# Optimization experiments

Measured on AMD Instinct MI355X. Metric: run time of the kernel, lower is better.

Reference implementation:

```python
import math
import jax, jax.numpy as jnp
from jax import lax

D_MODEL = 1024
BATCH = 4
SEQ = 8192
DEPTH = 2

N_MIXERS = 2
N_A_LAYERS = (DEPTH + 1) // 2
N_B_LAYERS = DEPTH // 2
DA_HEADS = 8
DA_HEAD_DIM = 64
DA_V_DIM = 2 * DA_HEAD_DIM
Q_BLOCK = 128
REL_BUCKETS = 32
REL_MAX_EXACT = REL_BUCKETS // 2
REL_MAX_DIST = 128
SGU_CHUNK = 128
SGU_WIDTH = D_MODEL
SGU_GROUPS = 8
SGU_GROUP_DIM = SGU_WIDTH // SGU_GROUPS
D_FF = 2816
N_MOD = 9
EPS = 1e-6
NEG_INF = -1e30


def rms_norm(x, g):
    x32 = x.astype(jnp.float32)
    y = x32 * lax.rsqrt(jnp.mean(x32 * x32, axis=-1, keepdims=True) + EPS)
    return (y * g.astype(jnp.float32)).astype(x.dtype)


def layer_norm(x, g, b):
    x32 = x.astype(jnp.float32)
    mu = jnp.mean(x32, axis=-1, keepdims=True)
    xc = x32 - mu
    y = xc * lax.rsqrt(jnp.mean(xc * xc, axis=-1, keepdims=True) + EPS)
    return (y * g.astype(jnp.float32) + b.astype(jnp.float32)).astype(x.dtype)


def modulate(h, shift, scale):
    return h * (1.0 + scale[:, None, :]) + shift[:, None, :]


def swiglu(h, wg, wu, wd):
    return (jax.nn.silu(h @ wg) * (h @ wu)) @ wd


def t5_bucket(rel):
    n = jnp.maximum(rel, 0)
    nf = jnp.maximum(n, 1).astype(jnp.float32)
    large = REL_MAX_EXACT + (jnp.log(nf / REL_MAX_EXACT) / math.log(REL_MAX_DIST / REL_MAX_EXACT)
                             * (REL_BUCKETS - REL_MAX_EXACT)).astype(jnp.int32)
    large = jnp.minimum(large, REL_BUCKETS - 1)
    return jnp.where(n < REL_MAX_EXACT, n, large)


def diff_attention(h, w_qkv, q_g, k_g, lq1, lk1, lq2, lk2, subln_g, w_o, rel_bias, lambda_init):
    B, S, _ = h.shape
    q, k, v = jnp.split(h @ w_qkv, 3, axis=-1)
    q = rms_norm(q.reshape(B, S, DA_HEADS, 2, DA_HEAD_DIM), q_g)
    k = rms_norm(k.reshape(B, S, DA_HEADS, 2, DA_HEAD_DIM), k_g)
    v32 = v.reshape(B, S, DA_HEADS, DA_V_DIM).astype(jnp.float32)
    k32 = k.astype(jnp.float32)
    f32 = jnp.float32
    lam = (jnp.exp(jnp.sum(lq1.astype(f32) * lk1.astype(f32)))
           - jnp.exp(jnp.sum(lq2.astype(f32) * lk2.astype(f32))) + lambda_init)
    scale = 1.0 / math.sqrt(DA_HEAD_DIM)
    nb = S // Q_BLOCK
    qb = q.reshape(B, nb, Q_BLOCK, DA_HEADS, 2, DA_HEAD_DIM).transpose(1, 0, 2, 3, 4, 5)
    k_pos = jnp.arange(S, dtype=jnp.int32)
    table = rel_bias.astype(f32)

    def block(args):
        q_blk, bi = args
        q_pos = bi * Q_BLOCK + jnp.arange(Q_BLOCK, dtype=jnp.int32)
        rel = q_pos[:, None] - k_pos[None, :]
        bias = jnp.where((rel >= 0)[..., None], table[t5_bucket(rel)], NEG_INF)
        bias = bias.transpose(2, 0, 1)
        logits = jnp.einsum('bqhcd,bkhcd->bhcqk', q_blk.astype(f32), k32) * scale + bias[None, :, None]
        p = jax.nn.softmax(logits, axis=-1)
        attn = p[:, :, 0] - lam * p[:, :, 1]
        o = jnp.einsum('bhqk,bkhe->bqhe', attn, v32)
        o = rms_norm(o, subln_g) * (1.0 - lambda_init)
        return o.reshape(B, Q_BLOCK, DA_HEADS * DA_V_DIM).astype(h.dtype)

    out = lax.map(block, (qb, jnp.arange(nb, dtype=jnp.int32)))
    out = out.transpose(1, 0, 2, 3).reshape(B, S, DA_HEADS * DA_V_DIM)
    return out @ w_o


def spatial_gating(h, w_in, ln_g, ln_b, w_s, b_s, w_out):
    B, S, _ = h.shape
    z = jax.nn.gelu(h @ w_in, approximate=False)
    u, v = jnp.split(z, 2, axis=-1)
    v = layer_norm(v, ln_g, ln_b)
    nc = S // SGU_CHUNK
    v = v.reshape(B, nc, SGU_CHUNK, SGU_GROUPS, SGU_GROUP_DIM)
    causal = jnp.tril(jnp.ones((SGU_CHUNK, SGU_CHUNK), dtype=w_s.dtype))
    mixed = jnp.einsum('gts,bnsgc->bntgc', w_s * causal, v) + b_s.T[:, :, None]
    gated = u * mixed.reshape(B, S, SGU_WIDTH)
    return gated @ w_out


def _normal(k, shape, std):
    return jax.random.normal(k, shape, jnp.float32) * std


def setup_inputs(seed: int = 0) -> dict:
    key = jax.random.key(seed)
    ks = jax.random.split(key, 32)
    D, F = D_MODEL, D_FF
    gain = lambda k, shape: 1.0 + _normal(k, shape, 0.1)
    return {
        'x': _normal(ks[0], (BATCH, SEQ, D), 1.0),
        'c': _normal(ks[1], (BATCH, D), 1.0),
        'rel_bias': _normal(ks[2], (REL_BUCKETS, DA_HEADS), 0.5),
        'ada_w': _normal(ks[3], (DEPTH, D, N_MOD * D), 0.5 * D ** -0.5),
        'ada_b': _normal(ks[4], (DEPTH, N_MOD * D), 0.02),
        'ln_ffn1': gain(ks[5], (DEPTH, D)),
        'ffn1_wg': _normal(ks[6], (DEPTH, D, F), D ** -0.5),
        'ffn1_wu': _normal(ks[7], (DEPTH, D, F), D ** -0.5),
        'ffn1_wd': _normal(ks[8], (DEPTH, F, D), F ** -0.5),
        'ln_mix': gain(ks[9], (DEPTH, D)),
        'ln_ffn2': gain(ks[10], (DEPTH, D)),
        'ffn2_wg': _normal(ks[11], (DEPTH, D, F), D ** -0.5),
        'ffn2_wu': _normal(ks[12], (DEPTH, D, F), D ** -0.5),
        'ffn2_wd': _normal(ks[13], (DEPTH, F, D), F ** -0.5),
        'ln_out': gain(ks[14], (DEPTH, D)),
        'attn_w_qkv': _normal(ks[15], (N_A_LAYERS, D, 3 * D), D ** -0.5),
        'attn_q_norm': gain(ks[16], (N_A_LAYERS, DA_HEAD_DIM)),
        'attn_k_norm': gain(ks[17], (N_A_LAYERS, DA_HEAD_DIM)),
        'attn_lq1': _normal(ks[18], (N_A_LAYERS, DA_HEAD_DIM), 0.1),
        'attn_lk1': _normal(ks[19], (N_A_LAYERS, DA_HEAD_DIM), 0.1),
        'attn_lq2': _normal(ks[20], (N_A_LAYERS, DA_HEAD_DIM), 0.1),
        'attn_lk2': _normal(ks[21], (N_A_LAYERS, DA_HEAD_DIM), 0.1),
        'attn_subln': gain(ks[22], (N_A_LAYERS, DA_V_DIM)),
        'attn_w_o': _normal(ks[23], (N_A_LAYERS, D, D), D ** -0.5),
        'sgu_w_in': _normal(ks[24], (N_B_LAYERS, D, 2 * SGU_WIDTH), D ** -0.5),
        'sgu_ln_g': gain(ks[25], (N_B_LAYERS, SGU_WIDTH)),
        'sgu_ln_b': _normal(ks[26], (N_B_LAYERS, SGU_WIDTH), 0.02),
        'sgu_w_s': _normal(ks[27], (N_B_LAYERS, SGU_GROUPS, SGU_CHUNK, SGU_CHUNK), SGU_CHUNK ** -0.5),
        'sgu_b_s': gain(ks[28], (N_B_LAYERS, SGU_GROUPS, SGU_CHUNK)),
        'sgu_w_out': _normal(ks[29], (N_B_LAYERS, SGU_WIDTH, D), SGU_WIDTH ** -0.5),
    }


def reference(x, c, rel_bias, ada_w, ada_b, ln_ffn1, ffn1_wg, ffn1_wu, ffn1_wd, ln_mix,
              ln_ffn2, ffn2_wg, ffn2_wu, ffn2_wd, ln_out, attn_w_qkv, attn_q_norm, attn_k_norm,
              attn_lq1, attn_lk1, attn_lq2, attn_lk2, attn_subln, attn_w_o, sgu_w_in, sgu_ln_g,
              sgu_ln_b, sgu_w_s, sgu_b_s, sgu_w_out):
    c_act = jax.nn.silu(c)
    for i in range(DEPTH):
        mod = c_act @ ada_w[i] + ada_b[i]
        sh1, sc1, g1, sh2, sc2, g2, sh3, sc3, g3 = jnp.split(mod, N_MOD, axis=-1)
        h = modulate(rms_norm(x, ln_ffn1[i]), sh1, sc1)
        x = x + 0.5 * g1[:, None, :] * swiglu(h, ffn1_wg[i], ffn1_wu[i], ffn1_wd[i])
        h = modulate(rms_norm(x, ln_mix[i]), sh2, sc2)
        j = i // N_MIXERS
        if i % N_MIXERS == 0:
            lambda_init = 0.8 - 0.6 * math.exp(-0.3 * i)
            mix = diff_attention(h, attn_w_qkv[j], attn_q_norm[j], attn_k_norm[j], attn_lq1[j],
                                 attn_lk1[j], attn_lq2[j], attn_lk2[j], attn_subln[j], attn_w_o[j],
                                 rel_bias, lambda_init)
        else:
            mix = spatial_gating(h, sgu_w_in[j], sgu_ln_g[j], sgu_ln_b[j], sgu_w_s[j], sgu_b_s[j],
                                 sgu_w_out[j])
        x = x + g2[:, None, :] * mix
        h = modulate(rms_norm(x, ln_ffn2[i]), sh3, sc3)
        x = x + 0.5 * g3[:, None, :] * swiglu(h, ffn2_wg[i], ffn2_wu[i], ffn2_wd[i])
        x = rms_norm(x, ln_out[i])
    return x
```

## Files before the change

kernel.hip:

```cpp
#include <hip/hip_runtime.h>
#include <hip/hip_cooperative_groups.h>
#include <cstdio>
#include <cstdint>
#include <cmath>
namespace cg = cooperative_groups;
template <int MASK> __device__ __forceinline__ float xadd(float v) {
    if constexpr (MASK == 32) { auto rr = __builtin_amdgcn_permlane32_swap(__float_as_uint(v), __float_as_uint(v), false, false); return __uint_as_float(rr[0]) + __uint_as_float(rr[1]); }
    else return v + __uint_as_float((unsigned)__builtin_amdgcn_ds_swizzle((int)__float_as_uint(v), (MASK << 10) | 0x1f));
}
template <int MASK> __device__ __forceinline__ float xmax(float v) {
    if constexpr (MASK == 32) { auto rr = __builtin_amdgcn_permlane32_swap(__float_as_uint(v), __float_as_uint(v), false, false); return fmaxf(__uint_as_float(rr[0]), __uint_as_float(rr[1])); }
    else return fmaxf(v, __uint_as_float((unsigned)__builtin_amdgcn_ds_swizzle((int)__float_as_uint(v), (MASK << 10) | 0x1f)));
}
__device__ __forceinline__ float wave_sum(float v) { v = xadd<1>(v); v = xadd<2>(v); v = xadd<4>(v); v = xadd<8>(v); v = xadd<16>(v); return xadd<32>(v); }
__device__ __forceinline__ float wave_max(float v) { v = xmax<1>(v); v = xmax<2>(v); v = xmax<4>(v); v = xmax<8>(v); v = xmax<16>(v); return xmax<32>(v); }
__device__ __forceinline__ int opaque_tid() { int t = threadIdx.x; asm volatile("" : "+v"(t)); return t; }
namespace pg8 {
#define PG8_LAS __attribute__((address_space(3)))
typedef unsigned short bf16_t;
typedef short bf16x8 __attribute__((ext_vector_type(8)));
typedef float f32x4 __attribute__((ext_vector_type(4)));
typedef unsigned u32x4 __attribute__((ext_vector_type(4)));
constexpr int BM = 256, BK = 64, HALF = 128, HTB = HALF * BK * 2  , STAGE_BYTES = 8 * HTB, NXCD = 8, WGM = 8;

// ... 235 lines not shown
        PG8_WAIT_V(6); PG8_BAR;
    } else {
        PG8_STAGE(PG8_SB(0, 0), cB, voffB); PG8_STAGE(PG8_SA(0, 0), cA, voffA); PG8_STAGE(PG8_SB(0, 1), cB + hstep, voffB); PG8_STAGE(PG8_SA(0, 1), cA + hstep, voffA);
        if (wr == 1) PG8_BAR;
        PG8_WAIT_V(4); PG8_BAR;
        PG8_STAGE(PG8_SB(1, 0), cB + kstep, voffB); PG8_STAGE(PG8_SA(1, 0), cA + kstep, voffA); PG8_STAGE(PG8_SB(1, 1), cB + hstep + kstep, voffB);
        PG8_WAIT_V(6); PG8_BAR;
    }
    for (;;) {
        const bool has_next = S.next(ui + 1, nxt);
        const char* nA = has_next ? (const char*)g.A + (size_t)nxt.pm * tstep : cA; const char* nB = has_next ? (const char*)g.Bt + (size_t)nxt.pn * tstep : cB;
        for (int t = 0; t < nt; t += 2) {
            const bool last = (t == nt - 2);
            const char* a1 = cA + (size_t)(t + 1) * kstep;
            const char* a2 = last ? nA : cA + (size_t)(t + 2) * kstep; const char* b2 = last ? nB : cB + (size_t)(t + 2) * kstep;
            const char* a3 = a2 + kstep; const char* b3 = b2 + kstep;
            if (last && has_next) S.a_ready(nxt);
            if constexpr (SP2) {
            PG8_LDB(B0, 0, 0); PG8_LDB(B1, 0, 1); PG8_SCHED; PG8_LDA(At, 0, 0); PG8_STAGE(PG8_SA(1, 1), a1 + hstep, voffA);
            PG8_WAIT_V(8); PG8_WAIT_L(0); PG8_BAR; PG8_MMA(0, 0, At, B0); PG8_MMA(0, 1, At, B1); PG8_BAR; PG8_SCHED;
            PG8_LDA(At, 0, 1); PG8_STAGE(PG8_SB(0, 0), b2, voffB); PG8_STAGE(PG8_SB(0, 1), b2 + hstep, voffB); PG8_STAGE(PG8_SA(0, 0), a2, voffA);
            PG8_WAIT_V(8); PG8_WAIT_L(0); PG8_BAR; PG8_MMA(1, 0, At, B0); PG8_MMA(1, 1, At, B1); PG8_BAR; PG8_SCHED;
            PG8_LDB(B0, 1, 0); PG8_LDB(B1, 1, 1); PG8_SCHED; PG8_LDA(At, 1, 0); PG8_STAGE(PG8_SA(0, 1), a2 + hstep, voffA);
            PG8_WAIT_V(8); PG8_WAIT_L(0); PG8_BAR; PG8_MMA(0, 0, At, B0); PG8_MMA(0, 1, At, B1); PG8_BAR; PG8_SCHED;
            PG8_LDA(At, 1, 1); PG8_STAGE(PG8_SB(1, 0), b3, voffB); PG8_STAGE(PG8_SB(1, 1), b3 + hstep, voffB); PG8_STAGE(PG8_SA(1, 0), a3, voffA);
            PG8_WAIT_V(8); PG8_WAIT_L(0); PG8_BAR; PG8_MMA(1, 0, At, B0); PG8_MMA(1, 1, At, B1); PG8_BAR; PG8_SCHED;
            } else {
            PG8_LDB(B0, 0, 0); PG8_SCHED; PG8_LDA(At, 0, 0); PG8_STAGE(PG8_SA(1, 1), a1 + hstep, voffA);
            PG8_WAIT_L(8); PG8_BAR; PG8_WAIT_L(0); PG8_MMA(0, 0, At, B0); PG8_BAR; PG8_SCHED;
            PG8_LDB(B1, 0, 1); PG8_STAGE(PG8_SB(0, 0), b2, voffB);
            PG8_BAR; PG8_WAIT_L(0); PG8_MMA(0, 1, At, B1); PG8_BAR;
            PG8_LDA(At, 0, 1); PG8_STAGE(PG8_SA(0, 0), a2, voffA);
            PG8_BAR; PG8_WAIT_L(0); PG8_MMA(1, 0, At, B0); PG8_BAR; PG8_SCHED;
            PG8_STAGE(PG8_SB(0, 1), b2 + hstep, voffB);
            PG8_WAIT_V(6); PG8_BAR; PG8_MMA(1, 1, At, B1); PG8_BAR;
            PG8_LDB(B0, 1, 0); PG8_SCHED; PG8_LDA(At, 1, 0); PG8_STAGE(PG8_SA(0, 1), a2 + hstep, voffA);
            PG8_WAIT_L(8); PG8_BAR; PG8_WAIT_L(0); PG8_MMA(0, 0, At, B0); PG8_BAR; PG8_SCHED;
            PG8_LDB(B1, 1, 1); PG8_STAGE(PG8_SB(1, 0), b3, voffB);
            PG8_BAR; PG8_WAIT_L(0); PG8_MMA(0, 1, At, B1); PG8_BAR;
            PG8_LDA(At, 1, 1); PG8_STAGE(PG8_SA(1, 0), a3, voffA);
            PG8_BAR; PG8_WAIT_L(0); PG8_MMA(1, 0, At, B0); PG8_BAR; PG8_SCHED;
            PG8_STAGE(PG8_SB(1, 1), b3 + hstep, voffB);
            PG8_WAIT_V(6); PG8_BAR; PG8_MMA(1, 1, At, B1); PG8_BAR;
            }
        }
        if constexpr (ALIGN_EPI) { if (wr == 0) PG8_BAR; }
        if constexpr (!Epi::AFTER_DRAIN) { E(acc, cur, wr, wc, fr, fq); S.done(cur); }
        if (!has_next) break;
#pragma unroll
        for (int a = 0; a < 2; ++a)
#pragma unroll
            for (int b = 0; b < 2; ++b)
#pragma unroll
                for (int m = 0; m < 4; ++m)
#pragma unroll
                    for (int n = 0; n < 2; ++n) acc[a][b][m][n] = (f32x4){0.f, 0.f, 0.f, 0.f};
        cur = nxt; cA = nA; cB = nB; ++ui;
        if constexpr (ALIGN_EPI) { if (wr == 1) PG8_BAR; }
    }
    PG8_WAIT_V(0);
    if constexpr (!ALIGN_EPI) { if (wr == 0) PG8_BAR; }
    PG8_BAR;
    if constexpr (Epi::AFTER_DRAIN) { E.fused(acc, cur, wr, wc, fr, fq, lds, wid, lane); S.done(cur); }
#undef PG8_SA
#undef PG8_SB
#undef PG8_STAGE
#undef PG8_LDA
#undef PG8_LDB
#undef PG8_MMA
#undef PG8_WAIT_V
#undef PG8_WAIT_L
#undef PG8_BAR
#undef PG8_SCHED
}
}

namespace att {
#define ALDS __attribute__((address_space(3)))
typedef short bf16x8 __attribute__((ext_vector_type(8)));
typedef short s16x4 __attribute__((ext_vector_type(4)));
typedef float f32x16 __attribute__((ext_vector_type(16)));
typedef float f32x2 __attribute__((ext_vector_type(2)));
typedef unsigned u32x4 __attribute__((ext_vector_type(4)));
typedef unsigned short bf16_t;
constexpr int SEQ = 8192, DM = 1024, KVB = 64, QU = 128, NSLOT = 4, SLOT = 16384;
constexpr int L_K = 0, L_V = NSLOT * SLOT, L_LUT = 131072, L_LB = L_LUT + 512;
constexpr float LOG2E = 1.4426950408889634f, C2 = 0.125f * LOG2E;
__device__ __forceinline__ int crow(int r, int hi) { return (r & 3) + 8 * (r >> 2) + 4 * hi; }
__device__ __forceinline__ void glds16(const void* gsrc, unsigned lds_dst) { unsigned keep;
    asm volatile("s_mov_b32 %0, m0\n\ts_mov_b32 m0, %2\n\ts_nop 0\n\tglobal_load_lds_dwordx4 %1, off\n\ts_mov_b32 m0, %0" : "=&s"(keep) : "v"(gsrc), "s"(lds_dst) : "memory"); }
__device__ __forceinline__ void glds16s(unsigned voff, const void* sbase, unsigned lds_dst) { unsigned keep;
    asm volatile("s_mov_b32 %0, m0\n\ts_mov_b32 m0, %3\n\ts_nop 0\n\tglobal_load_lds_dwordx4 %1, %2\n\ts_mov_b32 m0, %0" : "=&s"(keep) : "v"(voff), "s"(sbase), "s"(lds_dst) : "memory"); }
__device__ __forceinline__ unsigned cvtpk(float lo, float hi) { typedef float f2 __attribute__((ext_vector_type(2))); typedef __bf16 b2 __attribute__((ext_vector_type(2)));
    f2 v = {lo, hi}; b2 r = __builtin_convertvector(v, b2); return __builtin_bit_cast(unsigned, r); }
__device__ __forceinline__ float bf2f(short s) { return __uint_as_float(((unsigned)(unsigned short)s) << 16); }
typedef short v4i16_t __attribute__((ext_vector_type(4)));
__device__ __forceinline__ s16x4 vtr(const ALDS unsigned char* p) { return __builtin_bit_cast(s16x4, __builtin_amdgcn_ds_read_tr16_b64_v4i16((ALDS v4i16_t*)p)); }
#define ATT_WAIT_BAR(N) asm volatile("s_waitcnt vmcnt(" #N ") lgkmcnt(0)\n\ts_barrier" ::: "memory")

__device__ __forceinline__ float attn_head_setup(ALDS unsigned char* lds, const float* relb, int h) {
    const int tid = threadIdx.x; ALDS float* lut = (ALDS float*)(lds + L_LUT);
    if (tid < 128) { const int n = tid; int bk; if (n < 16) bk = n; else { const int lg = 16 + (int)(logf((float)n / 16.0f) / logf(8.0f) * 16.0f); bk = lg < 31 ? lg : 31; }
        lut[tid] = (relb[bk * 8 + h] - relb[31 * 8 + h]) * LOG2E; }
    float bmax = -1e30f;
    for (int i = 0; i < 32; ++i) bmax = fmaxf(bmax, relb[i * 8 + h]);
    return (bmax - relb[31 * 8 + h]) * LOG2E;
}
__device__ __forceinline__ void attn_unit(int b, int h, int qb, const bf16_t* Q, const bf16_t* K, const bf16_t* V, bf16_t* O, ALDS unsigned char* lds,
                                          float bmax, float lut31, float lam, float kmaxn, const float* subg, float outscale) {
    const int tid = opaque_tid(), lane = tid & 63, r32 = lane & 31, hi = lane >> 5;
    const int wid = __builtin_amdgcn_readfirstlane(tid >> 6), comp = wid >> 2, qw = wid & 3;
    const long rowbase = (long)b * SEQ; const int q0 = qb * QU;
    const unsigned lds0 = (unsigned)(uintptr_t)lds;
    ALDS float* lut = (ALDS float*)(lds + L_LUT);
    const bf16_t* Kh = K + rowbase * DM + h * 128; const bf16_t* Vh = V + rowbase * DM + h * 128;
    const int gdma = ((lane >> 4) << 2) | (wid & 3);
    const unsigned dof0 = (unsigned)((4 * wid + (lane >> 4)) * DM + ((lane & 15) ^ gdma) * 8) * 2u, dof1 = dof0 + 32u * DM * 2u;
    const unsigned kdst = lds0 + L_K + wid * 1024, vdst = lds0 + L_V + wid * 1024;
#define ATT_DMA(t, s) do { const bf16_t* kt_ = Kh + (long)(t) * KVB * DM; const bf16_t* vt_ = Vh + (long)(t) * KVB * DM; const unsigned so_ = (unsigned)(s) * SLOT; \
        glds16s(dof0, kt_, (unsigned)__builtin_amdgcn_readfirstlane(kdst + so_)); glds16s(dof1, kt_, (unsigned)__builtin_amdgcn_readfirstlane(kdst + so_ + 8192)); \
        glds16s(dof0, vt_, (unsigned)__builtin_amdgcn_readfirstlane(vdst + so_)); glds16s(dof1, vt_, (unsigned)__builtin_amdgcn_readfirstlane(vdst + so_ + 8192)); } while (0)
    const int NT = 2 * (qb + 1);
    ATT_DMA(0, 0); ATT_DMA(1, 1); if (NT > 2) ATT_DMA(2, 2);
    const bf16_t* Qw = Q + (rowbase + q0 + qw * 32 + r32) * DM + h * 128 + comp * 64 + hi * 8;
    bf16x8 qr[4];
#pragma unroll
    for (int d0 = 0; d0 < 4; ++d0) qr[d0] = *(const bf16x8*)(Qw + d0 * 16);
    float ssq = 0.f;
#pragma unroll
    for (int d0 = 0; d0 < 4; ++d0)
#pragma unroll
        for (int i = 0; i < 8; ++i) { const float f = bf2f(qr[d0][i]); ssq += f * f; }
    ssq = xadd<32>(ssq);
    const float bound = sqrtf(ssq) * kmaxn + bmax;
    const bool needshift = __any(bound > 60.0f);
    f32x16 o[4];
#pragma unroll
    for (int d0 = 0; d0 < 4; ++d0)
#pragma unroll
        for (int r = 0; r < 16; ++r) o[d0][r] = 0.f;
    float l = 0.f;
    const int qabs = q0 + qw * 32 + r32;
    const ALDS unsigned char* kp0 = lds + L_K + 256 * r32;
    int kofs[4]; { const int gk = ((r32 & 3) << 2) | ((r32 >> 2) & 3);
#pragma unroll
        for (int d0 = 0; d0 < 4; ++d0) kofs[d0] = 16 * ((8 * comp + 2 * d0 + hi) ^ gk); }
    const ALDS unsigned char* vp0 = lds + L_V;
    int vofs[4][2]; { const int blk = (lane >> 4) & 1, q = (lane & 15) >> 2, p = lane & 3;
#pragma unroll
        for (int c = 0; c < 4; ++c)
#pragma unroll
            for (int t2 = 0; t2 < 2; ++t2) { const int gv = (q << 2) | ((hi + 2 * t2) & 3); vofs[c][t2] = 256 * (4 * hi + 8 * t2 + q) + 16 * ((4 * c + 2 * blk + (p >> 1)) ^ gv) + 8 * (p & 1); } }
    if (NT > 2) ATT_WAIT_BAR(8); else ATT_WAIT_BAR(4);
    bf16x8 kf[8];
#pragma unroll
    for (int d0 = 0; d0 < 4; ++d0) { kf[2 * d0] = *(const ALDS bf16x8*)(kp0 + kofs[d0]); kf[2 * d0 + 1] = *(const ALDS bf16x8*)(kp0 + kofs[d0] + 8192); }
    f32x16 p0, p1; u32x4 w[4]; const f32x16 zero16 = {};
#define ATT_QK(t) do { \
        p0 = __builtin_amdgcn_mfma_f32_32x32x16_bf16(kf[0], qr[0], zero16, 0, 0, 0); p1 = __builtin_amdgcn_mfma_f32_32x32x16_bf16(kf[1], qr[0], zero16, 0, 0, 0); \
        _Pragma("unroll") for (int d0 = 1; d0 < 4; ++d0) { \
            p0 = __builtin_amdgcn_mfma_f32_32x32x16_bf16(kf[2 * d0], qr[d0], p0, 0, 0, 0); \
            p1 = __builtin_amdgcn_mfma_f32_32x32x16_bf16(kf[2 * d0 + 1], qr[d0], p1, 0, 0, 0); } } while (0)
#define ATT_SYNC(t) do { if ((t) + 1 < NT) { \
            if ((t) + 2 < NT) ATT_WAIT_BAR(4); else ATT_WAIT_BAR(0);         \
            if ((t) + 3 < NT) ATT_DMA((t) + 3, ((t) + 3) & 3); \
            const ALDS unsigned char* kp_ = kp0 + (((t) + 1) & 3) * SLOT; \
            _Pragma("unroll") for (int d0 = 0; d0 < 4; ++d0) { kf[2 * d0] = *(const ALDS bf16x8*)(kp_ + kofs[d0]); kf[2 * d0 + 1] = *(const ALDS bf16x8*)(kp_ + kofs[d0] + 8192); } } } while (0)
#define ATT_EXP(t) do { if ((t) >= NT - 4) { const int relb0 = qabs - ((t) * KVB + 4 * hi); \
            _Pragma("unroll") for (int r = 0; r < 16; ++r) { \
                const int rel = relb0 - ((r & 3) + 8 * (r >> 2)); const int rel1 = rel - 32; \
                const float a0 = lut[rel < 0 ? 0 : (rel > 127 ? 127 : rel)], a1 = lut[rel1 < 0 ? 0 : (rel1 > 127 ? 127 : rel1)]; \
                p0[r] = rel < 0 ? -INFINITY : p0[r] + a0; p1[r] = rel1 < 0 ? -INFINITY : p1[r] + a1; } } \
        if (needshift) { _Pragma("unroll") for (int r = 0; r < 16; ++r) { p0[r] -= bound; p1[r] -= bound; } } \
        float sacc = 0.f; \
        _Pragma("unroll") for (int r = 0; r < 16; ++r) { p0[r] = __builtin_amdgcn_exp2f(p0[r]); p1[r] = __builtin_amdgcn_exp2f(p1[r]); sacc += p0[r] + p1[r]; } \
        l += sacc; \
        w[0] = (u32x4){cvtpk(p0[0], p0[1]), cvtpk(p0[2], p0[3]), cvtpk(p0[4], p0[5]), cvtpk(p0[6], p0[7])}; \
        w[1] = (u32x4){cvtpk(p0[8], p0[9]), cvtpk(p0[10], p0[11]), cvtpk(p0[12], p0[13]), cvtpk(p0[14], p0[15])}; \
        w[2] = (u32x4){cvtpk(p1[0], p1[1]), cvtpk(p1[2], p1[3]), cvtpk(p1[4], p1[5]), cvtpk(p1[6], p1[7])}; \
        w[3] = (u32x4){cvtpk(p1[8], p1[9]), cvtpk(p1[10], p1[11]), cvtpk(p1[12], p1[13]), cvtpk(p1[14], p1[15])}; } while (0)
#define ATT_PV(t) do { const ALDS unsigned char* vp_ = vp0 + ((t) & 3) * SLOT; \
        _Pragma("unroll") for (int ks = 0; ks < 4; ++ks) { const bf16x8 pa = __builtin_bit_cast(bf16x8, w[ks]); \
            _Pragma("unroll") for (int d0 = 0; d0 < 4; ++d0) { \
                const s16x4 vl = vtr(vp_ + vofs[d0][0] + ks * 4096), vh = vtr(vp_ + vofs[d0][1] + ks * 4096); \
                const bf16x8 vf = (bf16x8){vl[0], vl[1], vl[2], vl[3], vh[0], vh[1], vh[2], vh[3]}; \
                o[d0] = __builtin_amdgcn_mfma_f32_32x32x16_bf16(pa, vf, o[d0], 0, 0, 0); } } } while (0)
    if (comp == 0) {
        for (int t = 0; t < NT; ++t) { ATT_QK(t); ATT_SYNC(t); ATT_EXP(t); ATT_PV(t); }
    } else {
        ATT_QK(0); ATT_EXP(0);
        for (int t = 0; t < NT; ++t) { ATT_SYNC(t); ATT_PV(t); if (t + 1 < NT) { ATT_QK(t + 1); ATT_EXP(t + 1); } }
    }
#undef ATT_QK
#undef ATT_SYNC
#undef ATT_EXP
#undef ATT_PV
    l = xadd<32>(l);
    ATT_WAIT_BAR(0);
    ALDS float* ob = (ALDS float*)lds + comp * (QU * 128);
    ALDS float* lb = (ALDS float*)(lds + L_LB);
    if (hi == 0) lb[comp * QU + qw * 32 + r32] = l;
#pragma unroll
    for (int d0 = 0; d0 < 4; ++d0)
#pragma unroll
        for (int r = 0; r < 16; ++r) ob[(qw * 32 + crow(r, hi)) * 128 + d0 * 32 + r32] = o[d0][r];
    ATT_WAIT_BAR(0);
    {
        typedef float f32x4_t __attribute__((ext_vector_type(4)));
        const int rsub = lane >> 4, c16 = lane & 15;
        const f32x4_t sg0 = *(const f32x4_t*)(subg + 8 * c16), sg1 = *(const f32x4_t*)(subg + 8 * c16 + 4);
#pragma unroll
        for (int it = 0; it < 4; ++it) {
            const int q = 16 * wid + 4 * it + rsub;
            const ALDS unsigned char* pa = lds + (q * 128 + 8 * c16) * 4;
            const f32x4_t a0 = *(const ALDS f32x4_t*)pa, a1 = *(const ALDS f32x4_t*)(pa + 16), b0 = *(const ALDS f32x4_t*)(pa + 65536), b1 = *(const ALDS f32x4_t*)(pa + 65536 + 16);
            const float i1 = 1.0f / lb[q], i2 = lam / lb[QU + q];
            const f32x4_t x0 = a0 * i1 - b0 * i2, x1 = a1 * i1 - b1 * i2;
            float ss = ((x0[0] * x0[0] + x0[1] * x0[1]) + (x0[2] * x0[2] + x0[3] * x0[3])) + ((x1[0] * x1[0] + x1[1] * x1[1]) + (x1[2] * x1[2] + x1[3] * x1[3]));
            ss = xadd<1>(ss); ss = xadd<2>(ss); ss = xadd<4>(ss); ss = xadd<8>(ss);
            const float rs = outscale * __builtin_amdgcn_rsqf(ss * (1.0f / 128.0f) + 1e-6f);
            const f32x4_t y0 = x0 * rs * sg0, y1 = x1 * rs * sg1;
            u32x4 w4; w4.x = cvtpk(y0[0], y0[1]); w4.y = cvtpk(y0[2], y0[3]); w4.z = cvtpk(y1[0], y1[1]); w4.w = cvtpk(y1[2], y1[3]);
            *(u32x4*)(O + (rowbase + q0 + q) * DM + h * 128 + 8 * c16) = w4;
        }
    }
    ATT_WAIT_BAR(0);
#undef ATT_DMA
}
}

#define LAS __attribute__((address_space(3)))
typedef unsigned short bf16;
typedef unsigned v4u __attribute__((ext_vector_type(4)));
typedef unsigned v2u __attribute__((ext_vector_type(2)));
typedef float f32x4 __attribute__((ext_vector_type(4)));
typedef float f32x2 __attribute__((ext_vector_type(2)));
typedef short bf16x8 __attribute__((ext_vector_type(8)));
constexpr int NWAVES = 8, NTHREADS = 512;
constexpr int M = 32768, D = 1024, F = 2816, SEQ = 8192, NB = 4, NMOD = 9 * 1024;
constexpr int LDS_BYTES = 147456;
constexpr size_t MiB = 1u << 20;
constexpr size_t WS_MOD = 0;
constexpr size_t WS_BV = 512 * 1024;
constexpr size_t WS_BAR = 960 * 1024;
constexpr size_t WS_SSQ = 1 * MiB;
constexpr size_t WS_W = 2 * MiB;
constexpr size_t W_FFN_STRIDE = 33 * MiB / 2;
constexpr size_t W_GU_BYTES = 11 * MiB;
constexpr size_t WS_WQKV = WS_W + 66 * MiB, WS_WO = WS_W + 72 * MiB, WS_WIN = WS_W + 74 * MiB, WS_WOUT = WS_W + 78 * MiB;
constexpr size_t WS_A = 83 * MiB;
constexpr size_t WS_O = 147 * MiB;
constexpr size_t WS_H = 211 * MiB;
constexpr size_t WS_Q = WS_H, WS_K = WS_H + 64 * MiB, WS_V = WS_H + 128 * MiB;
constexpr size_t WS_Z = WS_H, WS_G = WS_H + 128 * MiB;
constexpr size_t WS_END = 403 * MiB;

__device__ __forceinline__ unsigned pk2(float lo, float hi) { unsigned r; asm volatile("v_cvt_pk_bf16_f32 %0, %1, %2" : "=v"(r) : "v"(lo), "v"(hi)); return r; }
__device__ __forceinline__ float bf_lo(unsigned w) { return __uint_as_float(w << 16); }
__device__ __forceinline__ float bf_hi(unsigned w) { return __uint_as_float(w & 0xffff0000u); }
__device__ __forceinline__ void transpose_item(const float* W, int K, int N, bf16* WT, int kb, int n0, int row_base, LAS float* scr, int lane) {
    const int k0 = 64 * kb;
    f32x4 wv[8];
#pragma unroll
    for (int i = 0; i < 8; ++i) wv[i] = *(const f32x4*)(W + (size_t)(k0 + 8 * i + (lane >> 3)) * N + n0 + 4 * (lane & 7));
#pragma unroll
    for (int i = 0; i < 8; ++i) { LAS float* d = scr + (8 * i + (lane >> 3)) * 33 + 4 * (lane & 7); d[0] = wv[i].x; d[1] = wv[i].y; d[2] = wv[i].z; d[3] = wv[i].w; }
    asm volatile("s_waitcnt lgkmcnt(0)" ::: "memory");
    const int c = lane & 7;
#pragma unroll
    for (int j = 0; j < 4; ++j) { const int n = (lane >> 3) + 8 * j; const LAS float* s = scr + (8 * c) * 33 + n;
        v4u o; o.x = pk2(s[0 * 33], s[1 * 33]); o.y = pk2(s[2 * 33], s[3 * 33]); o.z = pk2(s[4 * 33], s[5 * 33]); o.w = pk2(s[6 * 33], s[7 * 33]);
        *(v4u*)(WT + (size_t)(row_base + n) * K + k0 + 8 * c) = o; }
    asm volatile("s_waitcnt lgkmcnt(0)" ::: "memory");
}

struct Params { const float* in[30]; float* out; unsigned char* ws; int ph_lo, ph_hi; };
struct PL {
    const LAS unsigned* d;
    __device__ __forceinline__ unsigned u(int i) const { return (unsigned)__builtin_amdgcn_readfirstlane((int)d[i]); }
    __device__ __forceinline__ const float* in(int i) const { const unsigned long long lo = u(2 * i), hi = u(2 * i + 1); return (const float*)(const __attribute__((address_space(1))) float*)((hi << 32) | lo); }
    __device__ __forceinline__ float* out() const { const unsigned long long lo = u(60), hi = u(61); return (float*)(__attribute__((address_space(1))) float*)((hi << 32) | lo); }
    __device__ __forceinline__ unsigned char* ws() const { const unsigned long long lo = u(62), hi = u(63); return (unsigned char*)(__attribute__((address_space(1))) unsigned char*)((hi << 32) | lo); }
};
enum { I_X = 0, I_C, I_RELB, I_ADAW, I_ADAB, I_LNF1, I_F1G, I_F1U, I_F1D, I_LNMIX, I_LNF2, I_F2G, I_F2U, I_F2D, I_LNOUT, I_WQKV, I_QN, I_KN, I_LQ1, I_LK1, I_LQ2, I_LK2, I_SUBLN, I_WO,
       I_WIN, I_SLNG, I_SLNB, I_SWS, I_SBS, I_WOUT };
constexpr int NPHASE = 17;
#ifndef PHMASK
#define PHMASK 0xff
#endif

__device__ __forceinline__ void convert_weights(const PL& P, LAS unsigned char* lds, int gw, int NGW, int wave, int lane) {
    LAS float* scr = (LAS float*)(lds + wave * 8448);
    constexpr int IT_F = 1408, IT_FFN = 12 * IT_F, IT_QKV = 1536, IT_WO = 512, IT_WIN = 1024, IT_WOUT = 512;
    constexpr int NITEMS = IT_FFN + IT_QKV + IT_WO + IT_WIN + IT_WOUT;
    for (int it = gw; it < NITEMS; it += NGW) {
        int r = it;
        if (r < IT_FFN) {
            const int mi = r / IT_F, ri = r % IT_F; const int l = mi / 6, w = mi % 6; const int f = w / 3, kind = w % 3;
            bf16* gu = (bf16*)(P.ws() + WS_W + (size_t)(l * 2 + f) * W_FFN_STRIDE); bf16* dn = (bf16*)((unsigned char*)gu + W_GU_BYTES);
            if (kind < 2) { const float* W = (f == 0 ? (kind == 0 ? P.in(I_F1G) : P.in(I_F1U)) : (kind == 0 ? P.in(I_F2G) : P.in(I_F2U))) + (size_t)l * D * F; const int nblk = F / 32, kb = ri / nblk, n0 = 32 * (ri % nblk);
                transpose_item(W, D, F, gu, kb, n0, 256 * (n0 >> 7) + (n0 & 127) + 128 * kind, scr, lane); }
            else { const float* W = (f == 0 ? P.in(I_F1D) : P.in(I_F2D)) + (size_t)l * F * D; const int nblk = D / 32, kb = ri / nblk, n0 = 32 * (ri % nblk);
                transpose_item(W, F, D, dn, kb, n0, n0, scr, lane); }
            continue;
        }
        r -= IT_FFN;
        if (r < IT_QKV) { const int nblk = 3072 / 32, kb = r / nblk, n0 = 32 * (r % nblk); const int pn = n0 >> 8, rr = n0 & 255, wc = rr >> 6, bj = (rr >> 5) & 1;
            transpose_item(P.in(I_WQKV), D, 3072, (bf16*)(P.ws() + WS_WQKV), kb, n0, 256 * pn + 128 * bj + 32 * wc, scr, lane); continue; }
        r -= IT_QKV;
        if (r < IT_WO) { const int nblk = D / 32, kb = r / nblk, n0 = 32 * (r % nblk); transpose_item(P.in(I_WO), D, D, (bf16*)(P.ws() + WS_WO), kb, n0, n0, scr, lane); continue; }
        r -= IT_WO;
        if (r < IT_WIN) { const int nblk = 2048 / 32, kb = r / nblk, n0 = 32 * (r % nblk); transpose_item(P.in(I_WIN), D, 2048, (bf16*)(P.ws() + WS_WIN), kb, n0, n0, scr, lane); continue; }
        r -= IT_WIN;
        { const int nblk = D / 32, kb = r / nblk, n0 = 32 * (r % nblk); transpose_item(P.in(I_WOUT), D, D, (bf16*)(P.ws() + WS_WOUT), kb, n0, n0, scr, lane); }
    }
}

__device__ __forceinline__ void ada_phase(const PL& P, LAS unsigned char* lds, int vcu, int G, int tid, int wave, int lane) {
    if (vcu >= 144) return;
    LAS float* cact = (LAS float*)(lds + 69632);
    LAS float* red = (LAS float*)(lds + 86016);
    const float* c = P.in(I_C);
    for (int i = tid; i < 4096; i += NTHREADS) { const float x = c[i]; cact[i] = x / (1.0f + expf(-x)); }
    __syncthreads();
    float* mod = (float*)(P.ws() + WS_MOD);
    for (int item = vcu; item < 144; item += G) {
        const int l = item / 72, jb = item % 72;
        const float* W = P.in(I_ADAW) + (size_t)l * D * NMOD + jb * 128 + 2 * lane;
        float acc[4][2];
#pragma unroll
        for (int b = 0; b < 4; ++b) { acc[b][0] = 0.f; acc[b][1] = 0.f; }
#pragma unroll 8
        for (int kk = 0; kk < 128; ++kk) { const int k = wave * 128 + kk; const f32x2 w = *(const f32x2*)(W + (size_t)k * NMOD);
#pragma unroll
            for (int b = 0; b < 4; ++b) { const float cv = cact[b * 1024 + k]; acc[b][0] += cv * w.x; acc[b][1] += cv * w.y; } }
#pragma unroll
        for (int b = 0; b < 4; ++b) { red[(wave * 4 + b) * 128 + 2 * lane] = acc[b][0]; red[(wave * 4 + b) * 128 + 2 * lane + 1] = acc[b][1]; }
        __syncthreads();
        { const int b = tid >> 7, col = tid & 127; float s = 0.f;
#pragma unroll
            for (int w = 0; w < 8; ++w) s += red[(w * 4 + b) * 128 + col];
            mod[(size_t)(l * 4 + b) * NMOD + jb * 128 + col] = s + P.in(I_ADAB)[(size_t)l * NMOD + jb * 128 + col]; }
        __syncthreads();
    }
}

__device__ __forceinline__ void norm_phase(const float* xsrc, float* xdst, const float* gout, bf16* a, const float* g, const float* sh, const float* sc, int mode, int gw, int NGW, int lane) {
    for (int row = gw; row < M; row += NGW) {
// ... 328 lines not shown
```

Measured before the change: 4.147 ms.

## Software-pipeline attention QK with double-buffered score registers

Replaces the two warp-role-specific loop schedules with a single ping-pong loop that computes the QK scores for tile t+1 while applying softmax and PV to tile t, using two sets of score accumulators. K fragments are now loaded from LDS inside the QK step instead of being preloaded after each barrier. The intent is to overlap MFMA work with exp and LDS reads across all warps. The extra accumulators raise register pressure, and the loop steps by two, which assumes an even tile count NT.

Result: no change. 4.131 ms (-0.4%).

```diff
diff --git a/kernel.hip b/kernel.hip
--- a/kernel.hip
+++ b/kernel.hip
@@ -411,48 +411,42 @@
 #pragma unroll
             for (int t2 = 0; t2 < 2; ++t2) { const int gv = (q << 2) | ((hi + 2 * t2) & 3); vofs[c][t2] = 256 * (4 * hi + 8 * t2 + q) + 16 * ((4 * c + 2 * blk + (p >> 1)) ^ gv) + 8 * (p & 1); } }
     if (NT > 2) ATT_WAIT_BAR(8); else ATT_WAIT_BAR(4);
-    bf16x8 kf[8];
-#pragma unroll
-    for (int d0 = 0; d0 < 4; ++d0) { kf[2 * d0] = *(const ALDS bf16x8*)(kp0 + kofs[d0]); kf[2 * d0 + 1] = *(const ALDS bf16x8*)(kp0 + kofs[d0] + 8192); }
-    f32x16 p0, p1; u32x4 w[4]; const f32x16 zero16 = {};
-#define ATT_QK(t) do { \
-        p0 = __builtin_amdgcn_mfma_f32_32x32x16_bf16(kf[0], qr[0], zero16, 0, 0, 0); p1 = __builtin_amdgcn_mfma_f32_32x32x16_bf16(kf[1], qr[0], zero16, 0, 0, 0); \
-        _Pragma("unroll") for (int d0 = 1; d0 < 4; ++d0) { \
-            p0 = __builtin_amdgcn_mfma_f32_32x32x16_bf16(kf[2 * d0], qr[d0], p0, 0, 0, 0); \
-            p1 = __builtin_amdgcn_mfma_f32_32x32x16_bf16(kf[2 * d0 + 1], qr[d0], p1, 0, 0, 0); } } while (0)
-#define ATT_SYNC(t) do { if ((t) + 1 < NT) { \
+    f32x16 pA0, pA1, pB0, pB1; u32x4 w[4]; const f32x16 zero16 = {};
+#define ATT_QKP(P0, P1, t) do { const ALDS unsigned char* kp_ = kp0 + ((t) & 3) * SLOT; \
+        { const bf16x8 k0_ = *(const ALDS bf16x8*)(kp_ + kofs[0]), k1_ = *(const ALDS bf16x8*)(kp_ + kofs[0] + 8192); \
+          P0 = __builtin_amdgcn_mfma_f32_32x32x16_bf16(k0_, qr[0], zero16, 0, 0, 0); P1 = __builtin_amdgcn_mfma_f32_32x32x16_bf16(k1_, qr[0], zero16, 0, 0, 0); } \
+        _Pragma("unroll") for (int d0 = 1; d0 < 4; ++d0) { const bf16x8 k0_ = *(const ALDS bf16x8*)(kp_ + kofs[d0]), k1_ = *(const ALDS bf16x8*)(kp_ + kofs[d0] + 8192); \
+            P0 = __builtin_amdgcn_mfma_f32_32x32x16_bf16(k0_, qr[d0], P0, 0, 0, 0); P1 = __builtin_amdgcn_mfma_f32_32x32x16_bf16(k1_, qr[d0], P1, 0, 0, 0); } } while (0)
+#define ATT_BARX(t) do { if ((t) + 1 < NT) { \
             if ((t) + 2 < NT) ATT_WAIT_BAR(4); else ATT_WAIT_BAR(0);         \
-            if ((t) + 3 < NT) ATT_DMA((t) + 3, ((t) + 3) & 3); \
-            const ALDS unsigned char* kp_ = kp0 + (((t) + 1) & 3) * SLOT; \
-            _Pragma("unroll") for (int d0 = 0; d0 < 4; ++d0) { kf[2 * d0] = *(const ALDS bf16x8*)(kp_ + kofs[d0]); kf[2 * d0 + 1] = *(const ALDS bf16x8*)(kp_ + kofs[d0] + 8192); } } } while (0)
-#define ATT_EXP(t) do { if ((t) >= NT - 4) { const int relb0 = qabs - ((t) * KVB + 4 * hi); \
+            if ((t) + 3 < NT) ATT_DMA((t) + 3, ((t) + 3) & 3); } } while (0)
+#define ATT_EXPP(P0, P1, t) do { if ((t) >= NT - 4) { const int relb0 = qabs - ((t) * KVB + 4 * hi); \
             _Pragma("unroll") for (int r = 0; r < 16; ++r) { \
                 const int rel = relb0 - ((r & 3) + 8 * (r >> 2)); const int rel1 = rel - 32; \
                 const float a0 = lut[rel < 0 ? 0 : (rel > 127 ? 127 : rel)], a1 = lut[rel1 < 0 ? 0 : (rel1 > 127 ? 127 : rel1)]; \
-                p0[r] = rel < 0 ? -INFINITY : p0[r] + a0; p1[r] = rel1 < 0 ? -INFINITY : p1[r] + a1; } } \
-        if (needshift) { _Pragma("unroll") for (int r = 0; r < 16; ++r) { p0[r] -= bound; p1[r] -= bound; } } \
+                P0[r] = rel < 0 ? -INFINITY : P0[r] + a0; P1[r] = rel1 < 0 ? -INFINITY : P1[r] + a1; } } \
+        if (needshift) { _Pragma("unroll") for (int r = 0; r < 16; ++r) { P0[r] -= bound; P1[r] -= bound; } } \
         float sacc = 0.f; \
-        _Pragma("unroll") for (int r = 0; r < 16; ++r) { p0[r] = __builtin_amdgcn_exp2f(p0[r]); p1[r] = __builtin_amdgcn_exp2f(p1[r]); sacc += p0[r] + p1[r]; } \
+        _Pragma("unroll") for (int r = 0; r < 16; ++r) { P0[r] = __builtin_amdgcn_exp2f(P0[r]); P1[r] = __builtin_amdgcn_exp2f(P1[r]); sacc += P0[r] + P1[r]; } \
         l += sacc; \
-        w[0] = (u32x4){cvtpk(p0[0], p0[1]), cvtpk(p0[2], p0[3]), cvtpk(p0[4], p0[5]), cvtpk(p0[6], p0[7])}; \
-        w[1] = (u32x4){cvtpk(p0[8], p0[9]), cvtpk(p0[10], p0[11]), cvtpk(p0[12], p0[13]), cvtpk(p0[14], p0[15])}; \
-        w[2] = (u32x4){cvtpk(p1[0], p1[1]), cvtpk(p1[2], p1[3]), cvtpk(p1[4], p1[5]), cvtpk(p1[6], p1[7])}; \
-        w[3] = (u32x4){cvtpk(p1[8], p1[9]), cvtpk(p1[10], p1[11]), cvtpk(p1[12], p1[13]), cvtpk(p1[14], p1[15])}; } while (0)
+        w[0] = (u32x4){cvtpk(P0[0], P0[1]), cvtpk(P0[2], P0[3]), cvtpk(P0[4], P0[5]), cvtpk(P0[6], P0[7])}; \
+        w[1] = (u32x4){cvtpk(P0[8], P0[9]), cvtpk(P0[10], P0[11]), cvtpk(P0[12], P0[13]), cvtpk(P0[14], P0[15])}; \
+        w[2] = (u32x4){cvtpk(P1[0], P1[1]), cvtpk(P1[2], P1[3]), cvtpk(P1[4], P1[5]), cvtpk(P1[6], P1[7])}; \
+        w[3] = (u32x4){cvtpk(P1[8], P1[9]), cvtpk(P1[10], P1[11]), cvtpk(P1[12], P1[13]), cvtpk(P1[14], P1[15])}; } while (0)
 #define ATT_PV(t) do { const ALDS unsigned char* vp_ = vp0 + ((t) & 3) * SLOT; \
         _Pragma("unroll") for (int ks = 0; ks < 4; ++ks) { const bf16x8 pa = __builtin_bit_cast(bf16x8, w[ks]); \
             _Pragma("unroll") for (int d0 = 0; d0 < 4; ++d0) { \
                 const s16x4 vl = vtr(vp_ + vofs[d0][0] + ks * 4096), vh = vtr(vp_ + vofs[d0][1] + ks * 4096); \
                 const bf16x8 vf = (bf16x8){vl[0], vl[1], vl[2], vl[3], vh[0], vh[1], vh[2], vh[3]}; \
                 o[d0] = __builtin_amdgcn_mfma_f32_32x32x16_bf16(pa, vf, o[d0], 0, 0, 0); } } } while (0)
-    if (comp == 0) {
-        for (int t = 0; t < NT; ++t) { ATT_QK(t); ATT_SYNC(t); ATT_EXP(t); ATT_PV(t); }
-    } else {
-        ATT_QK(0); ATT_EXP(0);
-        for (int t = 0; t < NT; ++t) { ATT_SYNC(t); ATT_PV(t); if (t + 1 < NT) { ATT_QK(t + 1); ATT_EXP(t + 1); } }
-    }
-#undef ATT_QK
-#undef ATT_SYNC
-#undef ATT_EXP
+    ATT_QKP(pA0, pA1, 0);
+    for (int t = 0; t < NT; t += 2) {
+        ATT_BARX(t); ATT_QKP(pB0, pB1, t + 1); ATT_EXPP(pA0, pA1, t); ATT_PV(t);
+        ATT_BARX(t + 1); if (t + 2 < NT) ATT_QKP(pA0, pA1, t + 2); ATT_EXPP(pB0, pB1, t + 1); ATT_PV(t + 1);
+    }
+#undef ATT_QKP
+#undef ATT_BARX
+#undef ATT_EXPP
 #undef ATT_PV
     l = xadd<32>(l);
     ATT_WAIT_BAR(0);
```
